# Performance work log

Hardware: AMD Instinct MI355X
Metric: run time of the kernel (lower is better)

## Reference

```python
"""Hybrid parallel-branch residual block for a streaming (chunk-causal) encoder trunk.

Per layer (pre-norm, single mixer sub-layer):
  u = RMSNorm(x)
  one combined input projection of u -> columns partitioned among
    branch A (short gated conv):   B, C, x_in, z_A          (4 x W_A)
    branch B (Conformer conv):     glu value, glu gate, z_B (3 x W_B)
    branch X (memory cross-attn):  q, z_X                   (2 x W_X)
    merge gates:                   g_A, g_B, g_X            (3 x D_MODEL)
  y_A = W_outA( silu(z_A) * B * causal_dwconv3( C * x_in ) )
  y_B = W_outB( silu(z_B) * swish( LN( causal_dwconv31( GLU(.) ) ) ) )
  y_X = W_outX( silu(z_X) * softmax(q k^T / sqrt(dh)) v ),  k, v from RMSNorm(mem)
  x  = x + W_o( sig(g_A)*y_A + sig(g_B)*y_B + sig(g_X)*y_X )
Final RMSNorm.

Inputs: x (BATCH, SEQ, D_MODEL), mem (BATCH, MEM_LEN, D_MODEL), per-layer
parameters stacked on a leading DEPTH axis. Output: (BATCH, SEQ, D_MODEL).
All convolutions are left-padded (strictly causal), hence chunk-causal for CHUNK.
"""
import jax, jax.numpy as jnp
from jax import lax
import numpy as np

D_MODEL = 1024
BATCH = 4
SEQ = 8192
DEPTH = 1

MEM_LEN = 256
W_A = D_MODEL
CONV_A = 3
W_B = D_MODEL
CONV_B = 31
W_X = D_MODEL
N_HEADS_X = 4
HEAD_DIM_X = W_X // N_HEADS_X
EPS = 1e-6

SPLIT_SIZES = (
    W_A, W_A, W_A, W_A,
    W_B, W_B, W_B,
    W_X, W_X,
    D_MODEL, D_MODEL, D_MODEL,
)
IN_COLS = sum(SPLIT_SIZES)
SPLIT_POINTS = tuple(int(v) for v in np.cumsum(SPLIT_SIZES)[:-1])


def rmsnorm(x, g):
    xf = x.astype(jnp.float32)
    y = xf * lax.rsqrt(jnp.mean(xf * xf, axis=-1, keepdims=True) + EPS)
    return (y * g.astype(jnp.float32)).astype(x.dtype)


def layernorm(x, g, b):
    xf = x.astype(jnp.float32)
    mu = jnp.mean(xf, axis=-1, keepdims=True)
    xc = xf - mu
    var = jnp.mean(xc * xc, axis=-1, keepdims=True)
    y = xc * lax.rsqrt(var + EPS) * g.astype(jnp.float32) + b.astype(jnp.float32)
    return y.astype(x.dtype)


def causal_dwconv(x, w):
    k = w.shape[0]
    return lax.conv_general_dilated(
        x, w.astype(x.dtype)[:, None, :],
        window_strides=(1,), padding=[(k - 1, 0)],
        dimension_numbers=("NWC", "WIO", "NWC"),
        feature_group_count=x.shape[-1])


def memory_cross_attention(q, mem_n, w_kv):
    b, s, _ = q.shape
    kv = jnp.einsum("bmd,de->bme", mem_n, w_kv)
    k, v = jnp.split(kv, 2, axis=-1)
    qh = q.reshape(b, s, N_HEADS_X, HEAD_DIM_X)
    kh = k.reshape(b, -1, N_HEADS_X, HEAD_DIM_X)
    vh = v.reshape(b, -1, N_HEADS_X, HEAD_DIM_X)
    scores = jnp.einsum("bshd,bmhd->bhsm", qh, kh).astype(jnp.float32) * (HEAD_DIM_X ** -0.5)
    probs = jax.nn.softmax(scores, axis=-1).astype(q.dtype)
    o = jnp.einsum("bhsm,bmhd->bshd", probs, vh)
    return o.reshape(b, s, W_X)


def setup_inputs(seed: int = 0) -> dict:
    key = jax.random.key(seed)
    ks = jax.random.split(key, 20)
    f32 = jnp.float32
    nrm = lambda k, shape: jax.random.normal(k, shape, f32)
    return {
        "x": nrm(ks[0], (BATCH, SEQ, D_MODEL)),
        "mem": nrm(ks[1], (BATCH, MEM_LEN, D_MODEL)),
        "norm_g": 1.0 + 0.02 * nrm(ks[2], (DEPTH, D_MODEL)),
        "w_in": nrm(ks[3], (DEPTH, D_MODEL, IN_COLS)) * D_MODEL ** -0.5,
        "conv_a_w": nrm(ks[4], (DEPTH, CONV_A, W_A)) * CONV_A ** -0.5,
        "w_out_a": nrm(ks[5], (DEPTH, W_A, D_MODEL)) * W_A ** -0.5,
        "conv_b_w": nrm(ks[6], (DEPTH, CONV_B, W_B)) * CONV_B ** -0.5,
        "conv_b_b": 0.02 * nrm(ks[7], (DEPTH, W_B)),
        "ln_b_g": 1.0 + 0.02 * nrm(ks[8], (DEPTH, W_B)),
        "ln_b_b": 0.02 * nrm(ks[9], (DEPTH, W_B)),
        "w_out_b": nrm(ks[10], (DEPTH, W_B, D_MODEL)) * W_B ** -0.5,
        "mem_norm_g": 1.0 + 0.02 * nrm(ks[11], (DEPTH, D_MODEL)),
        "w_kv": nrm(ks[12], (DEPTH, D_MODEL, 2 * W_X)) * D_MODEL ** -0.5,
        "w_out_x": nrm(ks[13], (DEPTH, W_X, D_MODEL)) * W_X ** -0.5,
        "w_o": nrm(ks[14], (DEPTH, D_MODEL, D_MODEL)) * D_MODEL ** -0.5,
        "final_g": 1.0 + 0.02 * nrm(ks[15], (D_MODEL,)),
    }


def reference(x, mem, norm_g, w_in, conv_a_w, w_out_a, conv_b_w, conv_b_b,
              ln_b_g, ln_b_b, w_out_b, mem_norm_g, w_kv, w_out_x, w_o, final_g):
    h = x
    for l in range(DEPTH):
        u = rmsnorm(h, norm_g[l])
        proj = jnp.einsum("bsd,de->bse", u, w_in[l])
        (b_a, c_a, xin_a, z_a,
         val_b, gate_b, z_b,
         q_x, z_x,
         g_a, g_b, g_x) = jnp.split(proj, SPLIT_POINTS, axis=-1)

        ya = b_a * causal_dwconv(c_a * xin_a, conv_a_w[l])
        ya = jnp.einsum("bsc,cd->bsd", jax.nn.silu(z_a) * ya, w_out_a[l])

        yb = val_b * jax.nn.sigmoid(gate_b)
        yb = causal_dwconv(yb, conv_b_w[l]) + conv_b_b[l].astype(yb.dtype)
        yb = jax.nn.silu(layernorm(yb, ln_b_g[l], ln_b_b[l]))
        yb = jnp.einsum("bsc,cd->bsd", jax.nn.silu(z_b) * yb, w_out_b[l])

        mem_n = rmsnorm(mem, mem_norm_g[l])
        yx = memory_cross_attention(q_x, mem_n, w_kv[l])
        yx = jnp.einsum("bsc,cd->bsd", jax.nn.silu(z_x) * yx, w_out_x[l])

        merged = jax.nn.sigmoid(g_a) * ya + jax.nn.sigmoid(g_b) * yb + jax.nn.sigmoid(g_x) * yx
        h = h + jnp.einsum("bsd,de->bse", merged, w_o[l])
    return rmsnorm(h, final_g)
```

## Files before the change

kernel.hip:

```cpp
#include <hip/hip_runtime.h>
#include <cstdio>

#define LAS __attribute__((address_space(3)))
typedef unsigned short bf16_t;
typedef short bf16x8 __attribute__((ext_vector_type(8)));
typedef float f32x4 __attribute__((ext_vector_type(4)));
typedef float f32x2 __attribute__((ext_vector_type(2)));
typedef unsigned u32x4 __attribute__((ext_vector_type(4)));
typedef unsigned u32x2 __attribute__((ext_vector_type(2)));

constexpr int BM = 256, BK = 64, HALF = 128, HTB = HALF * BK * 2, STAGE_BYTES = 8 * HTB;
constexpr int LDS_BYTES = 147456;
constexpr int NTOK = 32768, DM = 1024, SEQ = 8192;
constexpr float EPS = 1e-6f;
constexpr size_t MiB = 1u << 20;
constexpr size_t TILE = (size_t)256 * 1024 * 2;
constexpr size_t WS_WIN = 0, WS_WOUT = 24 * MiB, WS_WO = 30 * MiB, WS_WKV = 32 * MiB, WS_MEMN = 36 * MiB, WS_KB = 38 * MiB, WS_VT = 40 * MiB;
constexpr size_t WS_ROWSS = 42 * MiB, WS_RSUM = 42 * MiB + 131072, WS_PAT = 43 * MiB, WS_GAH = 45 * MiB;
constexpr size_t WS_BAR = 47 * MiB;
constexpr size_t WS_HA = 48 * MiB, WS_SZB = 112 * MiB, WS_SZX = 176 * MiB, WS_GLU = 240 * MiB, WS_Q = 304 * MiB, WS_SGA = 368 * MiB, WS_SGB = 432 * MiB, WS_END = 496 * MiB;
constexpr size_t OUT_U = 0, OUT_SGX = 64 * MiB;

#define XB_TMO      128
#define XB_XCNT(j)  (256  + 64 * (j))
#define XB_XSUB(j)  (1280 + 64 * (j))
#define XB_XGEN(j)  (2304 + 64 * (j))
#define XB_TOP      3328
#define XB_TOPGEN   3392
#define XCD_BAR_WORDS 3456
#define XB_SPIN_CAP (1u << 18)

__device__ __forceinline__ unsigned xb_ld(unsigned* p)              { return __hip_atomic_load(p, __ATOMIC_RELAXED, __HIP_MEMORY_SCOPE_AGENT); }
__device__ __forceinline__ unsigned xb_add(unsigned* p, unsigned v) { return __hip_atomic_fetch_add(p, v, __ATOMIC_RELAXED, __HIP_MEMORY_SCOPE_AGENT); }
__device__ __forceinline__ unsigned xb_xcc_id() { return (unsigned)__builtin_amdgcn_s_getreg((3 << 11) | 20) & 0xFu; }
#define XB_SPIN(cond, bar) do { unsigned _sp = 0; while (cond) { __builtin_amdgcn_s_sleep(1); \
    if ((++_sp & 255u) == 0u) { if (xb_ld(&(bar)[XB_TMO])) break; if (_sp > XB_SPIN_CAP) { atomicAdd(&(bar)[XB_TMO], 1u); break; } } } } while (0)

struct XcdBarrier {
    unsigned* bar; unsigned x;
    volatile LAS unsigned* st;
};

__device__ __forceinline__ XcdBarrier xcd_barrier_post(unsigned* bar, volatile LAS unsigned* st) {
    XcdBarrier b; b.bar = bar; b.x = xb_xcc_id(); b.st = st;
    if (threadIdx.x == 0) (void)xb_add(&bar[XB_XCNT(b.x)], 1u);
    return b;
}
__device__ __forceinline__ void xcd_barrier_complete(unsigned* bar, unsigned x, unsigned& nloc, unsigned& nx) {
    const unsigned G = gridDim.x * gridDim.y * gridDim.z;
    unsigned sum, cnt, mine, sp = 0u;
    for (;;) {
        sum = 0u; cnt = 0u; mine = 0u;
#pragma unroll
        for (unsigned j = 0; j < 16; ++j) { const unsigned c = xb_ld(&bar[XB_XCNT(j)]); sum += c; cnt += (c > 0u) ? 1u : 0u; mine = (j == x) ? c : mine; }
        if (sum == G) break;
        __builtin_amdgcn_s_sleep(1);
        if ((++sp & 255u) == 0u) { if (xb_ld(&bar[XB_TMO])) break; if (sp > XB_SPIN_CAP) { atomicAdd(&bar[XB_TMO], 1u); break; } }
    }
    nloc = mine > 0u ? mine : 1u; nx = cnt > 0u ? cnt : 1u;
}

__device__ __forceinline__ void xcd_barrier(const XcdBarrier& b) {
    asm volatile("s_waitcnt vmcnt(0)" ::: "memory");
    __syncthreads();
    if (threadIdx.x == 0) {
        unsigned* bar = b.bar;
        __builtin_amdgcn_s_waitcnt(0);
        unsigned nloc = b.st[0], nx = b.st[1];
        if (nloc == 0u) { xcd_barrier_complete(bar, b.x, nloc, nx); b.st[0] = nloc; b.st[1] = nx; }
        const unsigned old = xb_add(&bar[XB_XSUB(b.x)], 1u);
        const unsigned gen = old / nloc;
        if (old + 1u == (gen + 1u) * nloc) {
            __builtin_amdgcn_fence(__ATOMIC_RELEASE, "agent");
            asm volatile("s_waitcnt vmcnt(0)" ::: "memory");
            const unsigned og = xb_add(&bar[XB_TOP], 1u);
            const unsigned tg = og / nx;
            if (og + 1u == (tg + 1u) * nx) xb_add(&bar[XB_TOPGEN], 1u);
            else XB_SPIN(xb_ld(&bar[XB_TOPGEN]) == tg, bar);
            __builtin_amdgcn_fence(__ATOMIC_ACQUIRE, "agent");
            xb_add(&bar[XB_XGEN(b.x)], 1u);
            asm volatile("s_waitcnt vmcnt(0)" ::: "memory");
        } else {
            XB_SPIN(xb_ld(&bar[XB_XGEN(b.x)]) == gen, bar);
            __builtin_amdgcn_fence(__ATOMIC_ACQUIRE, "agent");
            asm volatile("s_waitcnt vmcnt(0)" ::: "memory");
        }
    }
    __syncthreads();
}

#define GRID_SYNC() xcd_barrier(xb)

struct Params { const float* in[16]; float* out; unsigned char* ws; };

typedef __bf16 bf16x2_t __attribute__((ext_vector_type(2)));
__device__ __forceinline__ unsigned pk_bf16(float lo, float hi) { const f32x2 v = {lo, hi}; return __builtin_bit_cast(unsigned, __builtin_convertvector(v, bf16x2_t)); }
__device__ __forceinline__ float bf_lo(unsigned u) { return __uint_as_float(u << 16); }
__device__ __forceinline__ float bf_hi(unsigned u) { return __uint_as_float(u & 0xffff0000u); }
__device__ __forceinline__ float sigmoidf_(float x) { return __builtin_amdgcn_rcpf(1.0f + __builtin_amdgcn_exp2f(-1.44269504089f * x)); }
__device__ __forceinline__ float siluf_(float x) { return x * sigmoidf_(x); }
__device__ __forceinline__ u32x2 pk4(f32x4 v) { u32x2 r; r.x = pk_bf16(v[0], v[1]); r.y = pk_bf16(v[2], v[3]); return r; }
__device__ __forceinline__ f32x4 unpk4(u32x2 v) { return (f32x4){bf_lo(v.x), bf_hi(v.x), bf_lo(v.y), bf_hi(v.y)}; }
template <int CTRL> __device__ __forceinline__ float dppf(float old, float v) { return __int_as_float(__builtin_amdgcn_update_dpp(__float_as_int(old), __float_as_int(v), CTRL, 0xf, 0xf, false)); }
__device__ __forceinline__ float wave_sum(float v) {
#pragma unroll
    for (int o = 1; o < 64; o <<= 1) v += __shfl_xor(v, o);
    return v;
}

__device__ __forceinline__ int lds_byte(int r, int c) { const int st = (r >> 4) * 2 + (c >> 5), rr = r & 15, cc = c & 31, ob = rr * 64 + cc * 2; return st * 1024 + (ob ^ (((ob >> 9) & 1) << 5)); }
__device__ __forceinline__ void stage_rc(int b, int& R, int& C) { const int st = b / 1024, sb = b % 1024, swz = sb ^ (((sb >> 9) & 1) << 5); R = (st >> 1) * 16 + swz / 64; C = (st & 1) * 32 + (swz % 64) / 2; }

struct Unit { const char* A; const char* B; int pm, pn, kind; };
__device__ __forceinline__ size_t native_slot(int pm, int pn4, int w4, int ai, int m, int bj, int n, int lane) {
    return ((((size_t)(pm * 4 + pn4) * 8 + w4) * 32 + (((ai * 4 + m) * 2 + bj) * 2 + n)) * 64 + lane);
}

template <int WG = 8> __device__ __forceinline__ void remap_tile(int L, int nM, int nN, int& pm, int& pn) {
    const int nwg = nM * nN; int wgid = L;
    { const int q = nwg / 8, r = nwg % 8, xcd = wgid % 8, off = wgid / 8; wgid = (xcd < r ? xcd * (q + 1) : r * (q + 1) + (xcd - r) * q) + off; }
    const int nig = WG * nN, gid = wgid / nig, fm = gid * WG, gsz = (nM - fm) < WG ? (nM - fm) : WG;
    pm = fm + ((wgid % nig) % gsz); pn = (wgid % nig) / gsz;
}

template <class Epi, class Sched>
__device__ __forceinline__ void gemm_phase(LAS unsigned char* lds, const int lda, const int ldb, const int K, const Sched& S, const Epi& E) {
    int tid_ = threadIdx.x; asm volatile("" : "+v"(tid_));
    const int tid = tid_, wid = __builtin_amdgcn_readfirstlane(tid >> 6), lane = tid & 63, wr = wid >> 2, wc = wid & 3, fr = lane & 15, fq = lane >> 4;
    const int nt = K / BK;
    unsigned voffA[2], voffB[2];
#pragma unroll
    for (int i = 0; i < 2; ++i) { int R, C; stage_rc(tid * 16 + i * 8192, R, C); voffA[i] = (unsigned)(R * lda + C) * 2u; voffB[i] = (unsigned)(R * ldb + C) * 2u; }
    const size_t kstep = (size_t)(BK * 2);
    const size_t hstepA = (size_t)HALF * lda * 2, hstepB = (size_t)HALF * ldb * 2;
    const unsigned ldsw = (unsigned)wid * 1024u;
    const int aoff = lds_byte(wr * 64 + fr, fq * 8), boff = lds_byte(wc * 32 + fr, fq * 8);
#define GP_SA(b, h) (((b) * 2 + (h)) * HTB)
#define GP_SB(b, h) ((4 + (b) * 2 + (h)) * HTB)
#define GP_STAGE(bufoff, gbase, voff) do { _Pragma("unroll") for (int _i = 0; _i < 2; ++_i) \
        __builtin_amdgcn_global_load_lds((const unsigned*)((const char*)(gbase) + (voff)[_i]), (LAS unsigned*)(lds + (bufoff) + ldsw + _i * 8192), 16, 0, 0); } while (0)
#define GP_LDA(dst, b, h) do { _Pragma("unroll") for (int m = 0; m < 4; ++m) _Pragma("unroll") for (int k = 0; k < 2; ++k) dst[m][k] = *(const LAS bf16x8*)(lds + GP_SA(b, h) + aoff + m * 2048 + k * 1024); } while (0)
#define GP_LDB(dst, b, h) do { _Pragma("unroll") for (int n = 0; n < 2; ++n) _Pragma("unroll") for (int k = 0; k < 2; ++k) dst[n][k] = *(const LAS bf16x8*)(lds + GP_SB(b, h) + boff + n * 2048 + k * 1024); } while (0)
#define GP_MMA(ai, bj, At, Bt) do { __builtin_amdgcn_s_setprio(1); _Pragma("unroll") for (int m = 0; m < 4; ++m) _Pragma("unroll") for (int n = 0; n < 2; ++n) _Pragma("unroll") for (int k = 0; k < 2; ++k) \
        acc[ai][bj][m][n] = __builtin_amdgcn_mfma_f32_16x16x32_bf16(Bt[n][k], At[m][k], acc[ai][bj][m][n], 0, 0, 0); __builtin_amdgcn_s_setprio(0); } while (0)
#define GP_WAIT_V(n) asm volatile("s_waitcnt vmcnt(" #n ")" ::: "memory")
#define GP_WAIT_L(n) asm volatile("s_waitcnt lgkmcnt(" #n ")" ::: "memory")
#define GP_BAR __builtin_amdgcn_s_barrier()
#define GP_SCHED __builtin_amdgcn_sched_barrier(0)
    Unit cur, nxt; int ui = 0;
    if (!S.next(0, cur)) return;
    f32x4 acc[2][2][4][2];
#pragma unroll
    for (int a = 0; a < 2; ++a)
#pragma unroll
        for (int b = 0; b < 2; ++b)
#pragma unroll
            for (int m = 0; m < 4; ++m)
#pragma unroll
                for (int n = 0; n < 2; ++n) acc[a][b][m][n] = (f32x4){0.f, 0.f, 0.f, 0.f};
    bf16x8 At[4][2], B0[2][2], B1[2][2];
    const char* cA = cur.A; const char* cB = cur.B;
    GP_STAGE(GP_SB(0, 0), cB, voffB); GP_STAGE(GP_SB(0, 1), cB + hstepB, voffB); GP_STAGE(GP_SA(0, 0), cA, voffA); GP_STAGE(GP_SA(0, 1), cA + hstepA, voffA);
    if (wr == 1) GP_BAR;
    GP_WAIT_V(2); GP_BAR;
    GP_STAGE(GP_SB(1, 0), cB + kstep, voffB); GP_STAGE(GP_SA(1, 0), cA + kstep, voffA); GP_STAGE(GP_SB(1, 1), cB + hstepB + kstep, voffB);
    GP_WAIT_V(6); GP_BAR;
    for (;;) {
        const bool has_next = S.next(ui + 1, nxt);
        const char* nA = has_next ? nxt.A : cA; const char* nB = has_next ? nxt.B : cB;
        for (int t = 0; t < nt; t += 2) {
            const bool last = (t == nt - 2);
            const char* a1 = cA + (size_t)(t + 1) * kstep;
            const char* a2 = last ? nA : cA + (size_t)(t + 2) * kstep; const char* b2 = last ? nB : cB + (size_t)(t + 2) * kstep;
            const char* a3 = a2 + kstep; const char* b3 = b2 + kstep;
            GP_LDB(B0, 0, 0); GP_LDB(B1, 0, 1); GP_SCHED; GP_LDA(At, 0, 0); GP_STAGE(GP_SA(1, 1), a1 + hstepA, voffA);
            GP_WAIT_V(8); GP_WAIT_L(0); GP_BAR; GP_MMA(0, 0, At, B0); GP_MMA(0, 1, At, B1); GP_BAR; GP_SCHED;
            GP_LDA(At, 0, 1); GP_STAGE(GP_SB(0, 0), b2, voffB); GP_STAGE(GP_SB(0, 1), b2 + hstepB, voffB); GP_STAGE(GP_SA(0, 0), a2, voffA);
            GP_WAIT_V(8); GP_WAIT_L(0); GP_BAR; GP_MMA(1, 0, At, B0); GP_MMA(1, 1, At, B1); GP_BAR; GP_SCHED;
            GP_LDB(B0, 1, 0); GP_LDB(B1, 1, 1); GP_SCHED; GP_LDA(At, 1, 0); GP_STAGE(GP_SA(0, 1), a2 + hstepA, voffA);
            GP_WAIT_V(8); GP_WAIT_L(0); GP_BAR; GP_MMA(0, 0, At, B0); GP_MMA(0, 1, At, B1); GP_BAR; GP_SCHED;
            GP_LDA(At, 1, 1); GP_STAGE(GP_SB(1, 0), b3, voffB); GP_STAGE(GP_SB(1, 1), b3 + hstepB, voffB); GP_STAGE(GP_SA(1, 0), a3, voffA);
            GP_WAIT_V(8); GP_WAIT_L(0); GP_BAR; GP_MMA(1, 0, At, B0); GP_MMA(1, 1, At, B1); GP_BAR; GP_SCHED;
        }
        if (wr == 0) GP_BAR;
        E(acc, cur, wr, wc, fr, fq);
        if (!has_next) break;
#pragma unroll
        for (int a = 0; a < 2; ++a)
#pragma unroll
            for (int b = 0; b < 2; ++b)
#pragma unroll
                for (int m = 0; m < 4; ++m)
#pragma unroll
                    for (int n = 0; n < 2; ++n) acc[a][b][m][n] = (f32x4){0.f, 0.f, 0.f, 0.f};
        cur = nxt; cA = nA; cB = nB; ++ui;
        if (wr == 1) GP_BAR;
    }
    GP_WAIT_V(0);
    GP_BAR;
#undef GP_SA
#undef GP_SB
#undef GP_STAGE
#undef GP_LDA
#undef GP_LDB
#undef GP_MMA
#undef GP_WAIT_V
#undef GP_WAIT_L
#undef GP_BAR
#undef GP_SCHED
}

struct SchedP1 {
    const char *U, *Win, *Memn, *Wkv; int G, c;
    __device__ __forceinline__ bool next(int i, Unit& u) const {
        if (G == 256) {
            if (i < 24) { const int l = i * 32 + (c >> 3); int pm = l / 6, pn = 6 * (c & 7) + l % 6; pn = (pn % 3) * 16 + pn / 3;
                u.pm = pm; u.pn = pn; u.kind = pn >> 4; u.A = U + (size_t)pm * TILE; u.B = Win + (size_t)pn * TILE; return true; }
            if (i > 24 || c >= 32) return false;
            int L = c;
            if (L < 16) { u.pm = L >> 2; u.pn = L & 3; u.kind = 3; u.A = Memn + (size_t)u.pm * TILE; u.B = Wkv + (size_t)u.pn * TILE; }
            else { L -= 16; u.pm = L >> 2; u.pn = L & 3; u.kind = 4; u.A = Wkv + (size_t)(4 + u.pm) * TILE; u.B = Memn + (size_t)u.pn * TILE; }
            return true;
        }
        int L = i * G + c;
        if (L < 6144) { int pm, pn; remap_tile<4>(L, 128, 48, pm, pn); pn = (pn % 3) * 16 + pn / 3; u.pm = pm; u.pn = pn; u.kind = pn >> 4; u.A = U + (size_t)pm * TILE; u.B = Win + (size_t)pn * TILE; return true; }
        L -= 6144; if (L >= 32) return false;
        if (L < 16) { u.pm = L >> 2; u.pn = L & 3; u.kind = 3; u.A = Memn + (size_t)u.pm * TILE; u.B = Wkv + (size_t)u.pn * TILE; }
// ... 111 lines not shown
                        for (int n = 0; n < 2; ++n) {
                            const int r = r0 + ai * 128 + m * 16, c = c0 + bj * 128 + n * 16;
                            if (u.kind == 3) *(u32x2*)(KB + (size_t)(u.pm * 256 + r) * 1024 + u.pn * 256 + c) = pk4(acc[ai][bj][m][n]);
                            else             *(u32x2*)(VT + ((size_t)u.pn * 1024 + u.pm * 256 + r) * 256 + c) = pk4(acc[ai][bj][m][n]);
                        }
        }
    }
};
struct EpiS {
    bf16_t* Q; float* RSUM;
    __device__ __forceinline__ void operator()(const f32x4 (&acc)[2][2][4][2], const Unit& u, int wr, int wc, int fr, int fq) const {
#pragma unroll
        for (int ai = 0; ai < 2; ++ai)
#pragma unroll
            for (int m = 0; m < 4; ++m) {
                const int row = u.pm * 256 + ai * 128 + wr * 64 + m * 16 + fr; float rs = 0.f;
#pragma unroll
                for (int bj = 0; bj < 2; ++bj)
#pragma unroll
                    for (int n = 0; n < 2; ++n) {
                        const f32x4 s = acc[ai][bj][m][n]; f32x4 e;
#pragma unroll
                        for (int j = 0; j < 4; ++j) e[j] = __builtin_amdgcn_exp2f(1.44269504089f * s[j]);
                        const u32x2 w = pk4(e); const f32x4 er = unpk4(w); rs += (er[0] + er[1]) + (er[2] + er[3]);
                        *(u32x2*)(Q + (size_t)row * 1024 + u.pn * 256 + bj * 128 + wc * 32 + n * 16 + fq * 4) = w;
                    }
                rs += __shfl_xor(rs, 16); rs += __shfl_xor(rs, 32);
                if (fq == 0) unsafeAtomicAdd(RSUM + row * 4 + u.pn, rs);
            }
    }
};
struct EpiPV {
    const bf16_t* SZXN; bf16_t* HX; const float* RSUM;
    __device__ __forceinline__ void operator()(const f32x4 (&acc)[2][2][4][2], const Unit& u, int wr, int wc, int fr, int fq) const {
        const int w4 = wr * 4 + wc, lane = fq * 16 + fr;
#pragma unroll
        for (int ai = 0; ai < 2; ++ai) {
            u32x2 z[4][2][2]; float rs[4];
#pragma unroll
            for (int m = 0; m < 4; ++m) {
                rs[m] = RSUM[(u.pm * 256 + ai * 128 + wr * 64 + m * 16 + fr) * 4 + u.pn];
#pragma unroll
                for (int bj = 0; bj < 2; ++bj)
#pragma unroll
                    for (int n = 0; n < 2; ++n) z[m][bj][n] = ((const u32x2*)SZXN)[native_slot(u.pm, u.pn, w4, ai, m, bj, n, lane)];
            }
#pragma unroll
            for (int m = 0; m < 4; ++m) {
                const int row = u.pm * 256 + ai * 128 + wr * 64 + m * 16 + fr; const float inv = __builtin_amdgcn_rcpf(rs[m]);
#pragma unroll
                for (int bj = 0; bj < 2; ++bj)
#pragma unroll
                    for (int n = 0; n < 2; ++n)
                        *(u32x2*)(HX + (size_t)row * 1024 + u.pn * 256 + bj * 128 + wc * 32 + n * 16 + fq * 4) = pk4(unpk4(z[m][bj][n]) * (acc[ai][bj][m][n] * inv));
            }
        }
    }
};
__device__ __forceinline__ void ld8(u32x2 (&d)[8], const u32x2* p) {
    asm volatile("global_load_dwordx2 %0, %1, off"             : "=v"(d[0]) : "v"(p) : "memory");
    asm volatile("global_load_dwordx2 %0, %1, off offset:512"  : "=v"(d[1]) : "v"(p) : "memory");
    asm volatile("global_load_dwordx2 %0, %1, off offset:1024" : "=v"(d[2]) : "v"(p) : "memory");
    asm volatile("global_load_dwordx2 %0, %1, off offset:1536" : "=v"(d[3]) : "v"(p) : "memory");
    asm volatile("global_load_dwordx2 %0, %1, off offset:2048" : "=v"(d[4]) : "v"(p) : "memory");
    asm volatile("global_load_dwordx2 %0, %1, off offset:2560" : "=v"(d[5]) : "v"(p) : "memory");
    asm volatile("global_load_dwordx2 %0, %1, off offset:3072" : "=v"(d[6]) : "v"(p) : "memory");
    asm volatile("global_load_dwordx2 %0, %1, off offset:3584" : "=v"(d[7]) : "v"(p) : "memory");
}
__device__ __forceinline__ void tie8(u32x2 (&d)[8]) { asm volatile("" : "+v"(d[0]), "+v"(d[1]), "+v"(d[2]), "+v"(d[3]), "+v"(d[4]), "+v"(d[5]), "+v"(d[6]), "+v"(d[7])); }

struct EpiOut {
    const bf16_t *SGA, *SGB, *SGX; bf16_t* PART; bf16_t* MERGED;
    template <int G> __device__ __forceinline__ void run(const f32x4 (&acc)[2][2][4][2], const Unit& u, const bf16_t* SG, int wr, int wc, int fr, int fq) const {
        const int w4 = wr * 4 + wc, lane = fq * 16 + fr;
        const size_t base0 = native_slot(u.pm, u.pn, w4, 0, 0, 0, 0, lane);
        const u32x2* sg = (const u32x2*)SG + base0; u32x2* part = (u32x2*)PART + base0;
        u32x2 gA[2][8], pA[2][8], gB[2][8], pB[2][8], rs[16];
        ld8(gA[0], sg); ld8(gA[1], sg + 512); if (G > 0) { ld8(pA[0], part); ld8(pA[1], part + 512); }
        asm volatile("s_waitcnt vmcnt(0)" ::: "memory");
        tie8(gA[0]); tie8(gA[1]); if (G > 0) { tie8(pA[0]); tie8(pA[1]); }
#pragma unroll
        for (int k = 0; k < 16; ++k) { const int m = k >> 2, bj = (k >> 1) & 1, n = k & 1;
            f32x4 t = unpk4(gA[k >> 3][k & 7]) * acc[0][bj][m][n]; if (G > 0) t += unpk4(pA[k >> 3][k & 7]); rs[k] = pk4(t); }
        ld8(gB[0], sg + 1024); ld8(gB[1], sg + 1536); if (G > 0) { ld8(pB[0], part + 1024); ld8(pB[1], part + 1536); }
#pragma unroll
        for (int k = 0; k < 16; ++k) { const int m = k >> 2, bj = (k >> 1) & 1, n = k & 1;
            if (G < 2) part[k * 64] = rs[k];
            else *(u32x2*)(MERGED + (size_t)(u.pm * 256 + wr * 64 + m * 16 + fr) * 1024 + u.pn * 256 + bj * 128 + wc * 32 + n * 16 + fq * 4) = rs[k]; }
        asm volatile("s_waitcnt vmcnt(8)" ::: "memory");
        tie8(gB[0]); tie8(gB[1]); if (G > 0) { tie8(pB[0]); tie8(pB[1]); }
#pragma unroll
        for (int k = 0; k < 16; ++k) { const int m = k >> 2, bj = (k >> 1) & 1, n = k & 1;
            f32x4 t = unpk4(gB[k >> 3][k & 7]) * acc[1][bj][m][n]; if (G > 0) t += unpk4(pB[k >> 3][k & 7]);
            if (G < 2) part[(16 + k) * 64] = pk4(t);
            else *(u32x2*)(MERGED + (size_t)(u.pm * 256 + 128 + wr * 64 + m * 16 + fr) * 1024 + u.pn * 256 + bj * 128 + wc * 32 + n * 16 + fq * 4) = pk4(t); }
    }
    __device__ __forceinline__ void operator()(const f32x4 (&acc)[2][2][4][2], const Unit& u, int wr, int wc, int fr, int fq) const {
        if (u.kind == 0) run<0>(acc, u, SGA, wr, wc, fr, fq);
        else if (u.kind == 1) run<1>(acc, u, SGB, wr, wc, fr, fq);
        else run<2>(acc, u, SGX, wr, wc, fr, fq);
    }
};
struct EpiWo {
    const float* X; bf16_t* HN; float* ROWSS;
    __device__ __forceinline__ void operator()(const f32x4 (&acc)[2][2][4][2], const Unit& u, int wr, int wc, int fr, int fq) const {
        const int w4 = wr * 4 + wc, lane = fq * 16 + fr;
#pragma unroll
        for (int ai = 0; ai < 2; ++ai) {
            f32x4 xv[4][2][2];
#pragma unroll
            for (int m = 0; m < 4; ++m)
#pragma unroll
                for (int bj = 0; bj < 2; ++bj)
#pragma unroll
                    for (int n = 0; n < 2; ++n)
                        xv[m][bj][n] = *(const f32x4*)(X + (size_t)(u.pm * 256 + ai * 128 + wr * 64 + m * 16 + fr) * 1024 + u.pn * 256 + bj * 128 + wc * 32 + n * 16 + fq * 4);
#pragma unroll
            for (int m = 0; m < 4; ++m) {
                const int row = u.pm * 256 + ai * 128 + wr * 64 + m * 16 + fr; float ss = 0.f;
#pragma unroll
                for (int bj = 0; bj < 2; ++bj)
#pragma unroll
                    for (int n = 0; n < 2; ++n) {
                        const u32x2 hw = pk4(xv[m][bj][n] + acc[ai][bj][m][n]); const f32x4 h = unpk4(hw);
                        ((u32x2*)HN)[native_slot(u.pm, u.pn, w4, ai, m, bj, n, lane)] = hw; ss += (h[0] * h[0] + h[1] * h[1]) + (h[2] * h[2] + h[3] * h[3]);
                    }
                ss += __shfl_xor(ss, 16); ss += __shfl_xor(ss, 32);
                if (fq == 0) unsafeAtomicAdd(ROWSS + row, ss);
            }
        }
    }
};

// ... 72 lines not shown
            for (int i = 0; i < half; ++i) {
                const float ks = hi ? s[i + half] : s[i], ss = hi ? s[i] : s[i + half]; s[i] = ks + __shfl_xor(ss, off);
                const float kq = hi ? q[i + half] : q[i], sq = hi ? q[i] : q[i + half]; q[i] = kq + __shfl_xor(sq, off);
            }
        }
        s[0] += __shfl_xor(s[0], 2); q[0] += __shfl_xor(q[0], 2);
        s[0] += __shfl_xor(s[0], 1); q[0] += __shfl_xor(q[0], 1);
        if ((lane & 3) == 0) *(LAS f32x2*)(red + ((lane >> 2) * 8 + wid) * 2) = (f32x2){s[0], q[0]};
    }
    __syncthreads();
    if (has_next) {
#pragma unroll
        for (int q = 0; q < 4; ++q) { const int i = tid + q * 512; *(LAS u32x4*)(lds + ((34 + 16 * PH + 46 + (i >> 7)) & 63) * 2048 + (i & 127) * 16) = nx[q]; }
    }
    if (tid < 16) {
        float S = 0.f, Q2 = 0.f;
#pragma unroll
        for (int wv = 0; wv < 8; ++wv) { const f32x2 t = *(const LAS f32x2*)(red + (tid * 8 + wv) * 2); S += t[0]; Q2 += t[1]; }
        const float mean = S * (1.f / 1024.f), var = fmaxf(Q2 * (1.f / 1024.f) - mean * mean, 0.f);
        *(LAS f32x2*)(stats + tid * 2) = (f32x2){mean, 1.0f / sqrtf(var + EPS)};
    }
    __syncthreads();
    const f32x2 lg = *(const f32x2*)(lng + c2), lb = *(const f32x2*)(lnb + c2);
    unsigned zz[16];
#pragma unroll
    for (int t = 0; t < 16; ++t) zz[t] = *(const unsigned*)(SZB + (size_t)(t0 + t) * 1024 + c2);
#pragma unroll
    for (int t = 0; t < 16; ++t) {
        const f32x2 st = *(const LAS f32x2*)(stats + t * 2);
        const float y0 = (outv[t][0] - st[0]) * st[1] * lg[0] + lb[0], y1 = (outv[t][1] - st[0]) * st[1] * lg[1] + lb[1];
        *(unsigned*)(SZB + (size_t)(t0 + t) * 1024 + c2) = pk_bf16(bf_lo(zz[t]) * siluf_(y0), bf_hi(zz[t]) * siluf_(y1));
    }
}
__device__ __forceinline__ void conv31_phase(LAS unsigned char* lds, const bf16_t* GLU, bf16_t* SZB, const float* cw, const float* cb, const float* lng, const float* lnb, int G, int c) {
    int tid_ = threadIdx.x; asm volatile("" : "+v"(tid_));
    const int tid = tid_;
    LAS float* red = (LAS float*)(lds + 131072 + 1024);
    LAS float* stats = (LAS float*)(lds + 131072 + 3072);
    for (int run = c; run < NTOK / 128; run += G) {
        const int T0 = run * 128, tpos = T0 & (SEQ - 1);
        __syncthreads();
#pragma unroll
        for (int h = 0; h < 2; ++h) {
            int tf = tid; asm volatile("" : "+v"(tf));
            u32x4 tv[6];
#pragma unroll
            for (int q = 0; q < 6; ++q) { const int i = tf + (h * 6 + q) * 512, r = (i >> 7) < 46 ? (i >> 7) : 45; const int gr = (tpos - 30 + r >= 0) ? (T0 - 30 + r) : T0;
                tv[q] = *(const u32x4*)(GLU + (size_t)gr * 1024 + (i & 127) * 8); }
#pragma unroll
            for (int q = 0; q < 6; ++q) { const int i = tf + (h * 6 + q) * 512, r = i >> 7;
                if (r < 46) *(LAS u32x4*)(lds + ((34 + r) & 63) * 2048 + (i & 127) * 16) = (tpos - 30 + r >= 0) ? tv[q] : (u32x4){0u, 0u, 0u, 0u}; }
        }
        __syncthreads();
        conv31_chunk<0>(lds, red, stats, GLU, SZB, cw, cb, lng, lnb, T0, true, tid);
        conv31_chunk<1>(lds, red, stats, GLU, SZB, cw, cb, lng, lnb, T0 + 16, true, tid);
        conv31_chunk<2>(lds, red, stats, GLU, SZB, cw, cb, lng, lnb, T0 + 32, true, tid);
        conv31_chunk<3>(lds, red, stats, GLU, SZB, cw, cb, lng, lnb, T0 + 48, true, tid);
        conv31_chunk<0>(lds, red, stats, GLU, SZB, cw, cb, lng, lnb, T0 + 64, true, tid);
        conv31_chunk<1>(lds, red, stats, GLU, SZB, cw, cb, lng, lnb, T0 + 80, true, tid);
        conv31_chunk<2>(lds, red, stats, GLU, SZB, cw, cb, lng, lnb, T0 + 96, true, tid);
        conv31_chunk<3>(lds, red, stats, GLU, SZB, cw, cb, lng, lnb, T0 + 112, false, tid);
    }
    __syncthreads();
}

__global__ void __launch_bounds__(512, 2) fwd_megakernel(Params p) {
    extern __shared__ __attribute__((aligned(16))) unsigned char lds_raw[];
    LAS unsigned char* lds = (LAS unsigned char*)lds_raw;
    const int G = gridDim.x, bx = blockIdx.x;
    unsigned char* ws = p.ws; unsigned char* ob = (unsigned char*)p.out;
    const float *x = p.in[0], *mem = p.in[1], *norm_g = p.in[2], *w_in = p.in[3], *conv_a_w = p.in[4], *w_out_a = p.in[5], *conv_b_w = p.in[6], *conv_b_b = p.in[7],
                *ln_b_g = p.in[8], *ln_b_b = p.in[9], *w_out_b = p.in[10], *mem_norm_g = p.in[11], *w_kv = p.in[12], *w_out_x = p.in[13], *w_o = p.in[14], *final_g = p.in[15];
    bf16_t *WIN = (bf16_t*)(ws + WS_WIN), *WOUT = (bf16_t*)(ws + WS_WOUT), *WO = (bf16_t*)(ws + WS_WO), *WKV = (bf16_t*)(ws + WS_WKV), *MEMN = (bf16_t*)(ws + WS_MEMN),
           *KB = (bf16_t*)(ws + WS_KB), *VT = (bf16_t*)(ws + WS_VT), *PAT = (bf16_t*)(ws + WS_PAT), *GAH = (bf16_t*)(ws + WS_GAH), *HA = (bf16_t*)(ws + WS_HA), *SZB = (bf16_t*)(ws + WS_SZB),
           *SZX = (bf16_t*)(ws + WS_SZX), *GLU = (bf16_t*)(ws + WS_GLU), *Q = (bf16_t*)(ws + WS_Q), *SGA = (bf16_t*)(ws + WS_SGA), *SGB = (bf16_t*)(ws + WS_SGB),
           *U = (bf16_t*)(ob + OUT_U), *SGX = (bf16_t*)(ob + OUT_SGX);
    float *ROWSS = (float*)(ws + WS_ROWSS), *RSUM = (float*)(ws + WS_RSUM);
    bf16_t* MERGED = GLU;
    volatile LAS unsigned* xst = (volatile LAS unsigned*)(lds + 131072 + 512);
    if (threadIdx.x < 4) xst[threadIdx.x] = 0u;
    __syncthreads();
    XcdBarrier xb = xcd_barrier_post((unsigned*)(ws + WS_BAR), xst);

    {
        int tid_ = threadIdx.x; asm volatile("" : "+v"(tid_)); const int tid = tid_, lane = tid & 63, wave = tid >> 6;
        LAS float* scr = (LAS float*)(lds + wave * 16384);
        const int gw = bx * 8 + wave, NGW = G * 8;
        for (int it = gw; it < 9216; it += NGW) {
            int r = it;
            if (r < 6144) { const int g = r % 384; p0_transpose_item(w_in, 12288, WIN, (g >> 1) * 64 + (g & 1) * 16, (r / 384) * 64, true, scr, lane); continue; } r -= 6144;
            if (r < 512) { p0_transpose_item(w_out_a, 1024, WOUT, (r & 31) * 32, (r >> 5) * 64, false, scr, lane); continue; } r -= 512;
            if (r < 512) { p0_transpose_item(w_out_b, 1024, WOUT + (size_t)1024 * 1024, (r & 31) * 32, (r >> 5) * 64, false, scr, lane); continue; } r -= 512;
            if (r < 512) { p0_transpose_item(w_out_x, 1024, WOUT + (size_t)2048 * 1024, (r & 31) * 32, (r >> 5) * 64, false, scr, lane); continue; } r -= 512;
            if (r < 512) { p0_transpose_item(w_o, 1024, WO, (r & 31) * 32, (r >> 5) * 64, false, scr, lane); continue; } r -= 512;
            p0_transpose_item(w_kv, 2048, WKV, (r & 63) * 32, (r >> 6) * 64, false, scr, lane);
        }
        {
            const f32x4* gr = (const f32x4*)norm_g + lane; f32x4 gg[4];
#pragma unroll
            for (int j = 0; j < 4; ++j) gg[j] = gr[64 * j];
            for (int m = gw; m < NTOK; m += 4 * NGW) {
                f32x4 v[4][4];
#pragma unroll
                for (int r = 0; r < 4; ++r) { const f32x4* xr = (const f32x4*)(x + (size_t)(m + r * NGW) * 1024) + lane;
#pragma unroll
                    for (int j = 0; j < 4; ++j) v[r][j] = xr[64 * j]; }
#pragma unroll
                for (int r = 0; r < 4; ++r) {
                    float sq = 0.f;
#pragma unroll
                    for (int j = 0; j < 4; ++j) sq += (v[r][j][0] * v[r][j][0] + v[r][j][1] * v[r][j][1]) + (v[r][j][2] * v[r][j][2] + v[r][j][3] * v[r][j][3]);
                    const float rstd = 1.0f / sqrtf(wave_sum(sq) * (1.f / 1024.f) + EPS);
                    u32x2* o8 = (u32x2*)(U + (size_t)(m + r * NGW) * 1024) + lane;
#pragma unroll
                    for (int j = 0; j < 4; ++j) o8[64 * j] = pk4(v[r][j] * rstd * gg[j]);
                }
            }
        }
        for (int m = gw; m < 1024; m += NGW) rms_row_to_bf16(mem + (size_t)m * 1024, mem_norm_g, MEMN + (size_t)m * 1024, lane);
        for (int i = bx * 512 + tid; i < NTOK * 5; i += G * 512) ROWSS[i] = 0.f;
    }
    GRID_SYNC();

    {
        SchedP1 S{(const char*)U, (const char*)WIN, (const char*)MEMN, (const char*)WKV, G, bx};
        EpiP1 E{HA, GLU, SZB, SZX, Q, SGA, SGB, SGX, KB, VT, PAT, GAH, conv_a_w};
        gemm_phase(lds, 1024, 1024, 1024, S, E);
    }
    GRID_SYNC();

    {
        int tid_ = threadIdx.x; asm volatile("" : "+v"(tid_)); const int tid = tid_;
        for (int i = bx * 512 + tid; i < 512 * 256; i += G * 512) {
            const int blk = i >> 8, ch = (i & 255) * 4;
            if ((blk & 127) != 0) {
                const f32x4 w0 = *(const f32x4*)(conv_a_w + ch), w1 = *(const f32x4*)(conv_a_w + 1024 + ch);
                const f32x4 pt0 = unpk4(*(const u32x2*)(PAT + (size_t)((blk - 1) * 2 + 0) * 1024 + ch)), pt1 = unpk4(*(const u32x2*)(PAT + (size_t)((blk - 1) * 2 + 1) * 1024 + ch));
                const f32x4 g0 = unpk4(*(const u32x2*)(GAH + (size_t)(blk * 2 + 0) * 1024 + ch)), g1 = unpk4(*(const u32x2*)(GAH + (size_t)(blk * 2 + 1) * 1024 + ch));
                u32x2* h0 = (u32x2*)(HA + (size_t)(blk * 64) * 1024 + ch); u32x2* h1 = (u32x2*)(HA + (size_t)(blk * 64 + 1) * 1024 + ch);
                *h0 = pk4(unpk4(*h0) + g0 * (w1 * pt1 + w0 * pt0));
                *h1 = pk4(unpk4(*h1) + g1 * (w0 * pt1));
            }
        }
        { SchedAttn S{(const char*)Q, (const char*)KB, TILE, (size_t)512, G, bx}; EpiS E{Q, RSUM}; gemm_phase(lds, 1024, 1024, 256, S, E); }
        conv31_phase(lds, GLU, SZB, conv_b_w, conv_b_b, ln_b_g, ln_b_b, G, bx);
    }
    asm volatile("s_waitcnt vmcnt(0) lgkmcnt(0)" ::: "memory"); __syncthreads();
    __builtin_amdgcn_fence(__ATOMIC_ACQUIRE, "agent"); asm volatile("s_waitcnt vmcnt(0)" ::: "memory"); __syncthreads();

    { SchedAttn S{(const char*)Q, (const char*)VT, (size_t)1024 * 256 * 2, (size_t)256 * 256 * 2, G, bx}; EpiPV E{SZX, U  , RSUM}; gemm_phase(lds, 1024, 256, 256, S, E); }
    GRID_SYNC();

    { SchedOut S{(const char*)HA, (const char*)U, (const char*)WOUT, G, bx}; EpiOut E{SGA, SGB, SGX, Q  , MERGED}; gemm_phase(lds, 1024, 1024, 1024, S, E); }
    GRID_SYNC();

    { SchedWo S{(const char*)MERGED, (const char*)WO, G, bx}; EpiWo E{x, HA  , ROWSS}; gemm_phase(lds, 1024, 1024, 1024, S, E); }
    GRID_SYNC();

    {
        int tid_ = threadIdx.x; asm volatile("" : "+v"(tid_)); const int lane = tid_ & 63, w4 = tid_ >> 6, wr = w4 >> 2, wc = w4 & 3, fr = lane & 15, fq = lane >> 4;
        for (int L = bx; L < 512; L += G) {
            int pm, pn; remap_tile(L, 128, 4, pm, pn);
#pragma unroll
            for (int ai = 0; ai < 2; ++ai) {
                u32x2 hv[4][2][2]; float rs[4]; f32x4 gg[2][2];
#pragma unroll
                for (int m = 0; m < 4; ++m) {
                    rs[m] = ROWSS[pm * 256 + ai * 128 + wr * 64 + m * 16 + fr];
#pragma unroll
                    for (int bj = 0; bj < 2; ++bj)
#pragma unroll
                        for (int n = 0; n < 2; ++n) hv[m][bj][n] = ((const u32x2*)HA)[native_slot(pm, pn, w4, ai, m, bj, n, fq * 16 + fr)];
                }
#pragma unroll
                for (int bj = 0; bj < 2; ++bj)
#pragma unroll
                    for (int n = 0; n < 2; ++n) gg[bj][n] = *(const f32x4*)(final_g + pn * 256 + bj * 128 + wc * 32 + n * 16 + fq * 4);
#pragma unroll
                for (int m = 0; m < 4; ++m) {
                    const float rstd = 1.0f / sqrtf(rs[m] * (1.f / 1024.f) + EPS);
#pragma unroll
                    for (int bj = 0; bj < 2; ++bj)
#pragma unroll
                        for (int n = 0; n < 2; ++n)
                            *(f32x4*)(p.out + (size_t)(pm * 256 + ai * 128 + wr * 64 + m * 16 + fr) * 1024 + pn * 256 + bj * 128 + wc * 32 + n * 16 + fq * 4) = unpk4(hv[m][bj][n]) * rstd * gg[bj][n];
                }
            }
        }
    }
}

extern "C" void kernel_launch(void* const* d_in, const int* in_sizes, int n_in, void* d_out, int out_size, void* d_ws, size_t ws_size, hipStream_t stream) {
    static int grid_blocks = 0;
// ... 21 lines not shown
```

Measured before the change: 1.236 ms.

## Keep output-projection accumulators in registers across branches via gate-ratio rescaling

```diff
diff --git a/kernel.hip b/kernel.hip
--- a/kernel.hip
+++ b/kernel.hip
@@ -41,9 +41,9 @@
     volatile LAS unsigned* st;
 };
 
-__device__ __forceinline__ XcdBarrier xcd_barrier_post(unsigned* bar, volatile LAS unsigned* st) {
+__device__ __forceinline__ XcdBarrier xcd_barrier_post(unsigned* bar, volatile LAS unsigned* st, bool leader) {
     XcdBarrier b; b.bar = bar; b.x = xb_xcc_id(); b.st = st;
-    if (threadIdx.x == 0) (void)xb_add(&bar[XB_XCNT(b.x)], 1u);
+    if (leader) (void)xb_add(&bar[XB_XCNT(b.x)], 1u);
     return b;
 }
 __device__ __forceinline__ void xcd_barrier_complete(unsigned* bar, unsigned x, unsigned& nloc, unsigned& nx) {
@@ -60,10 +60,10 @@
     nloc = mine > 0u ? mine : 1u; nx = cnt > 0u ? cnt : 1u;
 }
 
-__device__ __forceinline__ void xcd_barrier(const XcdBarrier& b) {
+__device__ __forceinline__ void xcd_barrier(const XcdBarrier& b, bool leader) {
     asm volatile("s_waitcnt vmcnt(0)" ::: "memory");
     __syncthreads();
-    if (threadIdx.x == 0) {
+    if (leader) {
         unsigned* bar = b.bar;
         __builtin_amdgcn_s_waitcnt(0);
         unsigned nloc = b.st[0], nx = b.st[1];
@@ -89,7 +89,7 @@
     __syncthreads();
 }
 
-#define GRID_SYNC() xcd_barrier(xb)
+#define GRID_SYNC() xcd_barrier(xb, tid_of(widx) == 0)
 
 struct Params { const float* in[16]; float* out; unsigned char* ws; };
 
@@ -111,6 +111,7 @@
 __device__ __forceinline__ int lds_byte(int r, int c) { const int st = (r >> 4) * 2 + (c >> 5), rr = r & 15, cc = c & 31, ob = rr * 64 + cc * 2; return st * 1024 + (ob ^ (((ob >> 9) & 1) << 5)); }
 __device__ __forceinline__ void stage_rc(int b, int& R, int& C) { const int st = b / 1024, sb = b % 1024, swz = sb ^ (((sb >> 9) & 1) << 5); R = (st >> 1) * 16 + swz / 64; C = (st & 1) * 32 + (swz % 64) / 2; }
 
+__device__ __forceinline__ int tid_of(int widx) { int l; asm volatile("v_mbcnt_lo_u32_b32 %0, -1, 0\n\tv_mbcnt_hi_u32_b32 %0, -1, %0" : "=v"(l)); return widx * 64 + l; }
 struct Unit { const char* A; const char* B; int pm, pn, kind; };
 __device__ __forceinline__ size_t native_slot(int pm, int pn4, int w4, int ai, int m, int bj, int n, int lane) {
     return ((((size_t)(pm * 4 + pn4) * 8 + w4) * 32 + (((ai * 4 + m) * 2 + bj) * 2 + n)) * 64 + lane);
@@ -123,9 +124,12 @@
     pm = fm + ((wgid % nig) % gsz); pn = (wgid % nig) / gsz;
 }
 
+struct EpiOut;
+template <class Epi> __device__ __forceinline__ bool epi_keeps(const Epi&, const Unit&) { return false; }
+__device__ __forceinline__ bool epi_keeps(const EpiOut&, const Unit& u) { return u.kind < 2; }
 template <class Epi, class Sched>
-__device__ __forceinline__ void gemm_phase(LAS unsigned char* lds, const int lda, const int ldb, const int K, const Sched& S, const Epi& E) {
-    int tid_ = threadIdx.x; asm volatile("" : "+v"(tid_));
+__device__ __forceinline__ void gemm_phase(LAS unsigned char* lds, const int lda, const int ldb, const int K, const Sched& S, const Epi& E, const int widx) {
+    int tid_ = tid_of(widx); asm volatile("" : "+v"(tid_));
     const int tid = tid_, wid = __builtin_amdgcn_readfirstlane(tid >> 6), lane = tid & 63, wr = wid >> 2, wc = wid & 3, fr = lane & 15, fq = lane >> 4;
     const int nt = K / BK;
     unsigned voffA[2], voffB[2];
@@ -185,6 +189,7 @@
         if (wr == 0) GP_BAR;
         E(acc, cur, wr, wc, fr, fq);
         if (!has_next) break;
+        if (!epi_keeps(E, cur)) {
 #pragma unroll
         for (int a = 0; a < 2; ++a)
 #pragma unroll
@@ -193,6 +198,7 @@
                 for (int m = 0; m < 4; ++m)
 #pragma unroll
                     for (int n = 0; n < 2; ++n) acc[a][b][m][n] = (f32x4){0.f, 0.f, 0.f, 0.f};
+        }
         cur = nxt; cA = nA; cB = nB; ++ui;
         if (wr == 1) GP_BAR;
     }
@@ -370,7 +376,8 @@
 };
 struct EpiPV {
     const bf16_t* SZXN; bf16_t* HX; const float* RSUM;
-    __device__ __forceinline__ void operator()(const f32x4 (&acc)[2][2][4][2], const Unit& u, int wr, int wc, int fr, int fq) const {
+    __device__ __forceinline__ void operator()(const f32x4 (&acc)[2][2][4][2], const Unit& u, int wr, int wc, int fr_in, int fq_in) const {
+        int fr = fr_in, fq = fq_in; asm volatile("" : "+v"(fr), "+v"(fq));
         const int w4 = wr * 4 + wc, lane = fq * 16 + fr;
 #pragma unroll
         for (int ai = 0; ai < 2; ++ai) {
@@ -405,38 +412,50 @@
     asm volatile("global_load_dwordx2 %0, %1, off offset:3072" : "=v"(d[6]) : "v"(p) : "memory");
     asm volatile("global_load_dwordx2 %0, %1, off offset:3584" : "=v"(d[7]) : "v"(p) : "memory");
 }
+__device__ __forceinline__ void ld4(u32x2 (&d)[4], const u32x2* p) {
+    asm volatile("global_load_dwordx2 %0, %1, off"             : "=v"(d[0]) : "v"(p) : "memory");
+    asm volatile("global_load_dwordx2 %0, %1, off offset:512"  : "=v"(d[1]) : "v"(p) : "memory");
+    asm volatile("global_load_dwordx2 %0, %1, off offset:1024" : "=v"(d[2]) : "v"(p) : "memory");
+    asm volatile("global_load_dwordx2 %0, %1, off offset:1536" : "=v"(d[3]) : "v"(p) : "memory");
+}
+__device__ __forceinline__ void tie4(u32x2 (&d)[4]) { asm volatile("" : "+v"(d[0]), "+v"(d[1]), "+v"(d[2]), "+v"(d[3])); }
 __device__ __forceinline__ void tie8(u32x2 (&d)[8]) { asm volatile("" : "+v"(d[0]), "+v"(d[1]), "+v"(d[2]), "+v"(d[3]), "+v"(d[4]), "+v"(d[5]), "+v"(d[6]), "+v"(d[7])); }
 
 struct EpiOut {
-    const bf16_t *SGA, *SGB, *SGX; bf16_t* PART; bf16_t* MERGED;
-    template <int G> __device__ __forceinline__ void run(const f32x4 (&acc)[2][2][4][2], const Unit& u, const bf16_t* SG, int wr, int wc, int fr, int fq) const {
+    const bf16_t *SGA, *SGB, *SGX; bf16_t* MERGED;
+    template <int POS> __device__ __forceinline__ void run(f32x4 (&acc)[2][2][4][2], const Unit& u, const bf16_t* SG0, const bf16_t* SG1, int wr, int wc, int fr, int fq) const {
         const int w4 = wr * 4 + wc, lane = fq * 16 + fr;
         const size_t base0 = native_slot(u.pm, u.pn, w4, 0, 0, 0, 0, lane);
-        const u32x2* sg = (const u32x2*)SG + base0; u32x2* part = (u32x2*)PART + base0;
-        u32x2 gA[2][8], pA[2][8], gB[2][8], pB[2][8], rs[16];
-        ld8(gA[0], sg); ld8(gA[1], sg + 512); if (G > 0) { ld8(pA[0], part); ld8(pA[1], part + 512); }
-        asm volatile("s_waitcnt vmcnt(0)" ::: "memory");
-        tie8(gA[0]); tie8(gA[1]); if (G > 0) { tie8(pA[0]); tie8(pA[1]); }
-#pragma unroll
-        for (int k = 0; k < 16; ++k) { const int m = k >> 2, bj = (k >> 1) & 1, n = k & 1;
-            f32x4 t = unpk4(gA[k >> 3][k & 7]) * acc[0][bj][m][n]; if (G > 0) t += unpk4(pA[k >> 3][k & 7]); rs[k] = pk4(t); }
-        ld8(gB[0], sg + 1024); ld8(gB[1], sg + 1536); if (G > 0) { ld8(pB[0], part + 1024); ld8(pB[1], part + 1536); }
-#pragma unroll
-        for (int k = 0; k < 16; ++k) { const int m = k >> 2, bj = (k >> 1) & 1, n = k & 1;
-            if (G < 2) part[k * 64] = rs[k];
-            else *(u32x2*)(MERGED + (size_t)(u.pm * 256 + wr * 64 + m * 16 + fr) * 1024 + u.pn * 256 + bj * 128 + wc * 32 + n * 16 + fq * 4) = rs[k]; }
-        asm volatile("s_waitcnt vmcnt(8)" ::: "memory");
-        tie8(gB[0]); tie8(gB[1]); if (G > 0) { tie8(pB[0]); tie8(pB[1]); }
-#pragma unroll
-        for (int k = 0; k < 16; ++k) { const int m = k >> 2, bj = (k >> 1) & 1, n = k & 1;
-            f32x4 t = unpk4(gB[k >> 3][k & 7]) * acc[1][bj][m][n]; if (G > 0) t += unpk4(pB[k >> 3][k & 7]);
-            if (G < 2) part[(16 + k) * 64] = pk4(t);
-            else *(u32x2*)(MERGED + (size_t)(u.pm * 256 + 128 + wr * 64 + m * 16 + fr) * 1024 + u.pn * 256 + bj * 128 + wc * 32 + n * 16 + fq * 4) = pk4(t); }
-    }
-    __device__ __forceinline__ void operator()(const f32x4 (&acc)[2][2][4][2], const Unit& u, int wr, int wc, int fr, int fq) const {
-        if (u.kind == 0) run<0>(acc, u, SGA, wr, wc, fr, fq);
-        else if (u.kind == 1) run<1>(acc, u, SGB, wr, wc, fr, fq);
-        else run<2>(acc, u, SGX, wr, wc, fr, fq);
+        const u32x2* s0 = (const u32x2*)SG0 + base0; const u32x2* s1 = (const u32x2*)SG1 + base0;
+        u32x2 ga[2][4], gb[2][4];
+#define EO_ISSUE(e) do { ld4(ga[(e) & 1], s0 + (e) * 256); if (POS < 2) ld4(gb[(e) & 1], s1 + (e) * 256); } while (0)
+#define EO_TIE(e) do { tie4(ga[(e) & 1]); if (POS < 2) tie4(gb[(e) & 1]); } while (0)
+        EO_ISSUE(0); EO_ISSUE(1);
+#pragma unroll
+        for (int e = 0; e < 8; ++e) {
+            if (POS < 2) { if (e < 7) asm volatile("s_waitcnt vmcnt(8)" ::: "memory"); else asm volatile("s_waitcnt vmcnt(0)" ::: "memory"); }
+            else { if (e == 0) asm volatile("s_waitcnt vmcnt(4)" ::: "memory"); else if (e < 7) asm volatile("s_waitcnt vmcnt(8)" ::: "memory"); else asm volatile("s_waitcnt vmcnt(4)" ::: "memory"); }
+            EO_TIE(e);
+            const int ai = e >> 2, m = e & 3;
+#pragma unroll
+            for (int k = 0; k < 4; ++k) { const int bj = k >> 1, n = k & 1;
+                const f32x4 num = unpk4(ga[e & 1][k]);
+                if (POS < 2) { const f32x4 den = unpk4(gb[e & 1][k]); f32x4 r;
+#pragma unroll
+                    for (int j = 0; j < 4; ++j) r[j] = num[j] * __builtin_amdgcn_rcpf(fmaxf(den[j], 1e-30f));
+                    acc[ai][bj][m][n] *= r;
+                } else {
+                    *(u32x2*)(MERGED + (size_t)(u.pm * 256 + ai * 128 + wr * 64 + m * 16 + fr) * 1024 + u.pn * 256 + bj * 128 + wc * 32 + n * 16 + fq * 4) = pk4(num * acc[ai][bj][m][n]);
+                }
+            }
+            if (e + 2 < 8) EO_ISSUE(e + 2);
+        }
+#undef EO_ISSUE
+#undef EO_TIE
+    }
+    __device__ __forceinline__ void operator()(f32x4 (&acc)[2][2][4][2], const Unit& u, int wr, int wc, int fr, int fq) const {
+        if (u.kind < 2) run<0>(acc, u, SGA + ((size_t)u.kind << 25)  , u.kind == 0 ? SGB : SGX, wr, wc, fr, fq);
+        else run<2>(acc, u, SGX, SGX, wr, wc, fr, fq);
     }
 };
 struct EpiWo {
@@ -575,8 +594,8 @@
         *(unsigned*)(SZB + (size_t)(t0 + t) * 1024 + c2) = pk_bf16(bf_lo(zz[t]) * siluf_(y0), bf_hi(zz[t]) * siluf_(y1));
     }
 }
-__device__ __forceinline__ void conv31_phase(LAS unsigned char* lds, const bf16_t* GLU, bf16_t* SZB, const float* cw, const float* cb, const float* lng, const float* lnb, int G, int c) {
-    int tid_ = threadIdx.x; asm volatile("" : "+v"(tid_));
+__device__ __forceinline__ void conv31_phase(LAS unsigned char* lds, const bf16_t* GLU, bf16_t* SZB, const float* cw, const float* cb, const float* lng, const float* lnb, int G, int c, const int widx) {
+    int tid_ = tid_of(widx); asm volatile("" : "+v"(tid_));
     const int tid = tid_;
     LAS float* red = (LAS float*)(lds + 131072 + 1024);
     LAS float* stats = (LAS float*)(lds + 131072 + 3072);
@@ -621,12 +640,13 @@
     float *ROWSS = (float*)(ws + WS_ROWSS), *RSUM = (float*)(ws + WS_RSUM);
     bf16_t* MERGED = GLU;
     volatile LAS unsigned* xst = (volatile LAS unsigned*)(lds + 131072 + 512);
+    const int widx = __builtin_amdgcn_readfirstlane((int)threadIdx.x >> 6);
     if (threadIdx.x < 4) xst[threadIdx.x] = 0u;
     __syncthreads();
-    XcdBarrier xb = xcd_barrier_post((unsigned*)(ws + WS_BAR), xst);
+    XcdBarrier xb = xcd_barrier_post((unsigned*)(ws + WS_BAR), xst, threadIdx.x == 0);
 
     {
-        int tid_ = threadIdx.x; asm volatile("" : "+v"(tid_)); const int tid = tid_, lane = tid & 63, wave = tid >> 6;
+        int tid_ = tid_of(widx); asm volatile("" : "+v"(tid_)); const int tid = tid_, lane = tid & 63, wave = tid >> 6;
         LAS float* scr = (LAS float*)(lds + wave * 16384);
         const int gw = bx * 8 + wave, NGW = G * 8;
         for (int it = gw; it < 9216; it += NGW) {
@@ -668,12 +688,12 @@
     {
         SchedP1 S{(const char*)U, (const char*)WIN, (const char*)MEMN, (const char*)WKV, G, bx};
         EpiP1 E{HA, GLU, SZB, SZX, Q, SGA, SGB, SGX, KB, VT, PAT, GAH, conv_a_w};
-        gemm_phase(lds, 1024, 1024, 1024, S, E);
+        gemm_phase(lds, 1024, 1024, 1024, S, E, widx);
     }
     GRID_SYNC();
 
     {
-        int tid_ = threadIdx.x; asm volatile("" : "+v"(tid_)); const int tid = tid_;
+        int tid_ = tid_of(widx); asm volatile("" : "+v"(tid_)); const int tid = tid_;
         for (int i = bx * 512 + tid; i < 512 * 256; i += G * 512) {
             const int blk = i >> 8, ch = (i & 255) * 4;
             if ((blk & 127) != 0) {
@@ -685,23 +705,23 @@
                 *h1 = pk4(unpk4(*h1) + g1 * (w0 * pt1));
             }
         }
-        { SchedAttn S{(const char*)Q, (const char*)KB, TILE, (size_t)512, G, bx}; EpiS E{Q, RSUM}; gemm_phase(lds, 1024, 1024, 256, S, E); }
-        conv31_phase(lds, GLU, SZB, conv_b_w, conv_b_b, ln_b_g, ln_b_b, G, bx);
+        { SchedAttn S{(const char*)Q, (const char*)KB, TILE, (size_t)512, G, bx}; EpiS E{Q, RSUM}; gemm_phase(lds, 1024, 1024, 256, S, E, widx); }
+        conv31_phase(lds, GLU, SZB, conv_b_w, conv_b_b, ln_b_g, ln_b_b, G, bx, widx);
     }
     asm volatile("s_waitcnt vmcnt(0) lgkmcnt(0)" ::: "memory"); __syncthreads();
     __builtin_amdgcn_fence(__ATOMIC_ACQUIRE, "agent"); asm volatile("s_waitcnt vmcnt(0)" ::: "memory"); __syncthreads();
 
-    { SchedAttn S{(const char*)Q, (const char*)VT, (size_t)1024 * 256 * 2, (size_t)256 * 256 * 2, G, bx}; EpiPV E{SZX, U  , RSUM}; gemm_phase(lds, 1024, 256, 256, S, E); }
+    { SchedAttn S{(const char*)Q, (const char*)VT, (size_t)1024 * 256 * 2, (size_t)256 * 256 * 2, G, bx}; EpiPV E{SZX, U  , RSUM}; gemm_phase(lds, 1024, 256, 256, S, E, widx); }
     GRID_SYNC();
 
-    { SchedOut S{(const char*)HA, (const char*)U, (const char*)WOUT, G, bx}; EpiOut E{SGA, SGB, SGX, Q  , MERGED}; gemm_phase(lds, 1024, 1024, 1024, S, E); }
+    { SchedOut S{(const char*)HA, (const char*)U, (const char*)WOUT, G, bx}; EpiOut E{SGA, SGB, SGX, MERGED}; gemm_phase(lds, 1024, 1024, 1024, S, E, widx); }
     GRID_SYNC();
 
-    { SchedWo S{(const char*)MERGED, (const char*)WO, G, bx}; EpiWo E{x, HA  , ROWSS}; gemm_phase(lds, 1024, 1024, 1024, S, E); }
+    { SchedWo S{(const char*)MERGED, (const char*)WO, G, bx}; EpiWo E{x, HA  , ROWSS}; gemm_phase(lds, 1024, 1024, 1024, S, E, widx); }
     GRID_SYNC();
 
     {
-        int tid_ = threadIdx.x; asm volatile("" : "+v"(tid_)); const int lane = tid_ & 63, w4 = tid_ >> 6, wr = w4 >> 2, wc = w4 & 3, fr = lane & 15, fq = lane >> 4;
+        int tid_ = tid_of(widx); asm volatile("" : "+v"(tid_)); const int lane = tid_ & 63, w4 = tid_ >> 6, wr = w4 >> 2, wc = w4 & 3, fr = lane & 15, fq = lane >> 4;
         for (int L = bx; L < 512; L += G) {
             int pm, pn; remap_tile(L, 128, 4, pm, pn);
 #pragma unroll
```

Result: no change. 1.222 ms (-1.2%).
